# Performance work log

Hardware: AMD Instinct MI355X
Metric: run time of the kernel (lower is better)

## Reference

```python
import math
import jax
import jax.numpy as jnp
from jax import lax
import numpy as np

D_MODEL = 1024
BATCH = 2
SEQ = 8192
DEPTH = 4

GRID_W = 64
CTX_LEN = 256
N_MOD = 9
N_NORMS = 6
D_FF = 2816
MACARON_W = 0.5
NORM_EPS = 1e-6
NEG_INF = -1e30

HY_CH = 256
HY_ORDER = 2
HY_EMB = 33
HY_FILT = 64
HY_SHORT = 3
HY_TARGET = 1e-2
HY_FAST = 0.3
HY_SLOW = 1.5

RW_HEADS = 6
RW_HD = 64
RW_W = RW_HEADS * RW_HD
RW_DECAY_LORA = 64
RW_AAA_LORA = 64
RW_GATE_LORA = 128
RW_GN_EPS = 64e-5
ROPE_BASE = 10000.0

NA_HEADS = 6
NA_HD = 64
NA_W = NA_HEADS * NA_HD
WIN_ROWS = 8
WIN_COLS = 16
COL_BLOCK = 16
COL_BAND = 32

MIX_W = HY_CH + RW_W + NA_W
HY_IN = (HY_ORDER + 1) * HY_CH
RW_IN = 3 * RW_W + 2 * RW_DECAY_LORA + 2 * RW_AAA_LORA + RW_GATE_LORA
NA_IN = 3 * NA_W
IN_W = HY_IN + RW_IN + NA_IN


def rmsnorm(x, g):
    xf = x.astype(jnp.float32)
    y = xf * lax.rsqrt(jnp.mean(xf * xf, axis=-1, keepdims=True) + NORM_EPS)
    return (y * g.astype(jnp.float32)).astype(x.dtype)


def modulate(x, shift, scale):
    return x * (1 + scale) + shift


def swiglu(u, w_gu, w_dn):
    gate, up = jnp.split(u @ w_gu, 2, axis=-1)
    return (jax.nn.silu(gate) * up) @ w_dn


def ffn_sublayer(h, shift, scale, gate, g_pre, g_post, w_gu, w_dn):
    u = modulate(rmsnorm(h, g_pre), shift, scale)
    return h + MACARON_W * gate * rmsnorm(swiglu(u, w_gu, w_dn), g_post)


def centred_depthwise_conv(x, w, b):
    k = w.shape[0]
    half = k // 2
    L = x.shape[1]
    xp = jnp.pad(x, ((0, 0), (half, half), (0, 0)))
    return sum(xp[:, j:j + L] * w[j] for j in range(k)) + b


def neighbour_tokens(x):
    xp = jnp.pad(x, ((0, 0), (1, 1), (0, 0)))
    return xp[:, :-2], xp[:, 2:]


def axial_rope_tables(L, hd):
    nf = hd // 4
    t = jnp.arange(L)
    row = (t // GRID_W).astype(jnp.float32)
    col = (t % GRID_W).astype(jnp.float32)
    inv = ROPE_BASE ** (-jnp.arange(nf, dtype=jnp.float32) / nf)
    ang_r = row[:, None] * inv
    ang_c = col[:, None] * inv
    ang = jnp.concatenate([ang_r, ang_r, ang_c, ang_c], axis=-1)
    return jnp.cos(ang), jnp.sin(ang)


def apply_rope(x, cos, sin):
    sh = x.shape
    L, hd = cos.shape
    xa = x.reshape(sh[:-1] + (2, 2, hd // 4))
    rot = jnp.stack([-xa[..., 1, :], xa[..., 0, :]], axis=-2).reshape(sh)
    bshape = (1, L) + (1,) * (x.ndim - 3) + (hd,)
    return (x * cos.reshape(bshape) + rot * sin.reshape(bshape)).astype(x.dtype)


def hyena_filters(L, w1, b1, w2, b2, w3, freq):
    f32 = jnp.float32
    t = jnp.linspace(0.0, 1.0, L, dtype=f32)[:, None]
    bands = (HY_EMB - 1) // 2
    ang = 2.0 * math.pi * jnp.arange(L, dtype=f32)[:, None] / L
    fr = jnp.linspace(1e-4, bands - 1, bands, dtype=f32)[None, :]
    z = jnp.concatenate([t, jnp.cos(fr * ang), -jnp.sin(fr * ang)], axis=-1)
    fq = freq.astype(f32)
    h = jnp.sin(fq * (z @ w1.astype(f32) + b1.astype(f32)))
    h = jnp.sin(fq * (h @ w2.astype(f32) + b2.astype(f32)))
    h = (h @ w3.astype(f32)).reshape(L, HY_ORDER, 2, HY_CH)
    deltas = jnp.abs(jnp.linspace(math.log(HY_TARGET) / HY_SLOW, math.log(HY_TARGET) / HY_FAST, HY_CH, dtype=f32))
    return h * jnp.exp(-t * deltas)[:, None, None, :]


def bidir_long_conv(u, h_fwd, h_bwd, bias):
    L = u.shape[1]
    n = 2 * L
    k = jnp.concatenate([h_fwd, jnp.zeros_like(h_fwd[:1]), h_bwd[:0:-1]], axis=0)
    uf = u.astype(jnp.float32)
    y = jnp.fft.irfft(jnp.fft.rfft(uf, n=n, axis=1) * jnp.fft.rfft(k, n=n, axis=0)[None], n=n, axis=1)[:, :L]
    return (y + uf * bias.astype(jnp.float32)).astype(u.dtype)


def hyena_mixer(p, conv_w, conv_b, filters, bias):
    v, *gates = jnp.split(centred_depthwise_conv(p, conv_w, conv_b), HY_ORDER + 1, axis=-1)
    z = v
    for o, gate in enumerate(gates):
        z = gate * bidir_long_conv(z, filters[:, o, 0], filters[:, o, 1], bias[o])
    return z


def l2_normalize(x):
    xf = x.astype(jnp.float32)
    n = jnp.sqrt(jnp.sum(xf * xf, axis=-1, keepdims=True))
    return (xf / jnp.maximum(n, 1e-12)).astype(x.dtype)


def rwkv_inputs(p, mu, w0, w2, a0, a2, g2, k_k, k_a, rope_cs):
    B, L, _ = p.shape
    prev, nxt = neighbour_tokens(p)
    xs = p + mu[0] * (prev - p) + mu[1] * (nxt - p)
    i1 = 3 * RW_W + 2 * RW_DECAY_LORA
    r, k, v, wd, ad, gd = jnp.split(xs, [RW_W, 2 * RW_W, 3 * RW_W, i1, i1 + 2 * RW_AAA_LORA], axis=-1)
    heads = lambda t: t.reshape(t.shape[:-1] + (RW_HEADS, RW_HD))
    g = jax.nn.sigmoid(gd) @ g2
    wd = jnp.tanh(wd.reshape(B, L, 2, RW_DECAY_LORA))
    logw = -jax.nn.softplus(-(w0 + jnp.einsum('bldr,drc->bldc', wd, w2))) - 0.5
    decay = jnp.exp(-jnp.exp(logw.astype(jnp.float32)))
    a = jax.nn.sigmoid(a0 + jnp.einsum('bldr,drc->bldc', ad.reshape(B, L, 2, RW_AAA_LORA), a2))
    kk = l2_normalize(heads(k * k_k))
    k_dir = heads(k[:, :, None] * (1 + (a - 1) * k_a))
    b = kk[:, :, None] * heads(a)
    r, v = heads(r), heads(v)
    r_s, kk_s, k_s, b_s = r, kk, k_dir, b
    if rope_cs is not None:
        r_s, kk_s, k_s, b_s = (apply_rope(t, rope_cs[0], rope_cs[1]) for t in (r, kk, k_dir, b))
    return (r_s, heads(decay), k_s, v, -kk_s, b_s), (r, k_dir, v, g)


def wkv7_scan(state0, scan_in, d, reverse, emit):
    r, decay, k, v, a, b = scan_in
    seq = tuple(jnp.moveaxis(t.astype(jnp.float32), 1, 0) for t in (r, decay[:, :, d], k[:, :, d], v, a, b[:, :, d]))

    def step(S, inp):
        r_t, w_t, k_t, v_t, a_t, b_t = inp
        sa = jnp.einsum('bhij,bhj->bhi', S, a_t)
        S = S * w_t[:, :, None, :] + sa[..., None] * b_t[:, :, None, :] + v_t[..., None] * k_t[:, :, None, :]
        return S, (jnp.einsum('bhij,bhj->bhi', S, r_t) if emit else None)

    S, ys = lax.scan(step, state0, seq, reverse=reverse)
    return S, (jnp.moveaxis(ys, 0, 1) if emit else None)


def rwkv_output(y_f, y_b, out_in, r_k, ln_w, ln_b):
    r, k_dir, v, g = out_in
    B, L = y_f.shape[:2]
    y = y_f + y_b
    mean = jnp.mean(y, axis=-1, keepdims=True)
    var = jnp.mean(jnp.square(y - mean), axis=-1, keepdims=True)
    y = ((y - mean) * lax.rsqrt(var + RW_GN_EPS)).reshape(B, L, RW_W) * ln_w + ln_b
    bonus = jnp.sum(r[:, :, None] * k_dir * r_k, axis=(2, 4))[..., None] * v
    return (y.astype(g.dtype) + bonus.reshape(B, L, RW_W)) * g


def natten_column_tables():
    ncb = GRID_W // COL_BLOCK
    qcols = np.arange(GRID_W).reshape(ncb, COL_BLOCK)
    win0 = np.clip(qcols - WIN_COLS // 2, 0, GRID_W - WIN_COLS)
    band0 = np.clip(np.arange(ncb) * COL_BLOCK - WIN_COLS // 2, 0, GRID_W - COL_BAND)
    band_cols = band0[:, None] + np.arange(COL_BAND)
    kc = band_cols[:, None, :]
    valid = (kc >= win0[..., None]) & (kc < win0[..., None] + WIN_COLS)
    col_off = np.clip(kc - qcols[..., None] + WIN_COLS - 1, 0, 2 * WIN_COLS - 2)
    return band_cols, valid, col_off


def natten_latent(q, k, v, k_ctx, v_ctx, rpb):
    B, L = q.shape[:2]
    rows = L // GRID_W
    kr = min(WIN_ROWS, rows)
    ncb = GRID_W // COL_BLOCK
    band_cols, valid, col_off = natten_column_tables()
    valid = jnp.asarray(valid)
    grid = lambda t: t.reshape(B, rows, GRID_W, NA_HEADS, NA_HD)
    qg, kg, vg = grid(q), grid(k), grid(v)
    scale = NA_HD ** -0.5
    n_loc = kr * COL_BAND

    def row_block(i):
        start = jnp.clip(i - WIN_ROWS // 2, 0, rows - kr)
        q_i = lax.dynamic_index_in_dim(qg, i, axis=1, keepdims=False).reshape(B, ncb, COL_BLOCK, NA_HEADS, NA_HD)
        k_i = jnp.take(lax.dynamic_slice_in_dim(kg, start, kr, axis=1), band_cols, axis=2)
        v_i = jnp.take(lax.dynamic_slice_in_dim(vg, start, kr, axis=1), band_cols, axis=2)
        row_off = start + jnp.arange(kr) - i + WIN_ROWS - 1
        bias = jnp.transpose(rpb[:, row_off][:, :, col_off], (0, 2, 3, 1, 4))
        s_loc = jnp.einsum('bnqhd,brnkhd->bhnqrk', q_i, k_i).astype(jnp.float32) * scale + bias.astype(jnp.float32)
        s_loc = jnp.where(valid[:, :, None, :], s_loc, NEG_INF)
        s_ctx = jnp.einsum('bnqhd,bchd->bhnqc', q_i, k_ctx).astype(jnp.float32) * scale
        s = jnp.concatenate([s_loc.reshape(B, NA_HEADS, ncb, COL_BLOCK, n_loc), s_ctx], axis=-1)
        p = jax.nn.softmax(s, axis=-1).astype(v.dtype)
        p_loc = p[..., :n_loc].reshape(B, NA_HEADS, ncb, COL_BLOCK, kr, COL_BAND)
        o = jnp.einsum('bhnqrk,brnkhd->bnqhd', p_loc, v_i) + jnp.einsum('bhnqc,bchd->bnqhd', p[..., n_loc:], v_ctx)
        return o.reshape(B, GRID_W, NA_W)

    out = lax.map(row_block, jnp.arange(rows))
    return jnp.moveaxis(out, 0, 1).reshape(B, L, NA_W)


def context_attention(q, k, v):
    B, Lc = q.shape[:2]
    s = jnp.einsum('bqhd,bkhd->bhqk', q, k).astype(jnp.float32) * NA_HD ** -0.5
    p = jax.nn.softmax(s, axis=-1).astype(v.dtype)
    return jnp.einsum('bhqk,bkhd->bqhd', p, v).reshape(B, Lc, NA_W)


# ... rest of the reference not shown
```

## Files before the change

### kernel.hip

```cpp
#include <hip/hip_runtime.h>
#include <hip/hip_cooperative_groups.h>
#include <cstdio>
namespace cg = cooperative_groups;
__device__ __forceinline__ int otid() { int t = threadIdx.x; asm volatile("" : "+v"(t)); return t; }
namespace pg8 {
#define PG8_LAS __attribute__((address_space(3)))
typedef unsigned short bf16_t;
typedef short bf16x8 __attribute__((ext_vector_type(8)));
typedef float f32x4 __attribute__((ext_vector_type(4)));
typedef unsigned u32x4 __attribute__((ext_vector_type(4)));
constexpr int BM = 256, BK = 64, HALF = 128, HTB = HALF * BK * 2  , STAGE_BYTES = 8 * HTB, NXCD = 8, WGM = 8;

__host__ __device__ __forceinline__ int lds_byte(int r, int c) { const int st = (r >> 4) * 2 + (c >> 5), rr = r & 15, cc = c & 31, ob = rr * 64 + cc * 2; return st * 1024 + (ob ^ (((ob >> 9) & 1) << 5)); }
__host__ __device__ __forceinline__ void stage_rc(int b, int& R, int& C) { const int st = b / 1024, sb = b % 1024, swz = sb ^ (((sb >> 9) & 1) << 5); R = (st >> 1) * 16 + swz / 64; C = (st & 1) * 32 + (swz % 64) / 2; }
__host__ __device__ __forceinline__ int perm32(int rho) { const int n = rho >> 4, i = rho & 15; return 8 * (i >> 2) + 4 * n + (i & 3); }

struct Unit { int pm, pn, kt0, nkt; };
struct Gemm { const bf16_t* A; const bf16_t* Bt; int M, N, K; };
struct StaticOrder {
    int nM, nN, nwg, G, c;
    __host__ __device__ void init(int M, int N, int G_, int c_) { nM = M / BM; nN = N / BM; nwg = nM * nN; G = G_; c = c_; }
    __host__ __device__ bool next(int i, Unit& u) const {
        const long L = (long)i * G + c; if (L >= nwg) return false;
        int wgid = (int)L; { const int q = nwg / NXCD, r = nwg % NXCD, xcd = wgid % NXCD, off = wgid / NXCD; wgid = (xcd < r ? xcd * (q + 1) : r * (q + 1) + (xcd - r) * q) + off; }
// ... 681 lines not shown
        float m = -3.0e38f, lsum = 0.f;
        int b;
        if (row < TL) { b = row >> 13; const int t = row & (SEQ - 1), i = t >> 6, col = t & 63;
            const int start = min(max(i - 4, 0), 120), win0 = min(max(col - 8, 0), 48);
            for (int r = 0; r < 8; ++r) for (int kc = win0; kc < win0 + 16; ++kc) {
                const float bias = rpb[(h * 15 + (start + r - i + 7)) * 31 + (kc - col + 15)];
                natt_key(PNA, (size_t)b * SEQ + (start + r) * 64 + kc, hoff, q, bias, m, lsum, o); }
        } else b = (row - TL) >> 8;
        for (int c = 0; c < CTX; ++c) natt_key(PNA, (size_t)TL + b * CTX + c, hoff, q, 0.f, m, lsum, o);
        const float il = 1.0f / lsum;
#pragma unroll
        for (int j8 = 0; j8 < 2; ++j8) { u32x4 w; w.x = cvt_pk_bf16(o[j8 * 8 + 0] * il, o[j8 * 8 + 1] * il); w.y = cvt_pk_bf16(o[j8 * 8 + 2] * il, o[j8 * 8 + 3] * il);
            w.z = cvt_pk_bf16(o[j8 * 8 + 4] * il, o[j8 * 8 + 5] * il); w.w = cvt_pk_bf16(o[j8 * 8 + 6] * il, o[j8 * 8 + 7] * il);
            *(u32x4*)(MIX + (size_t)row * D + 640 + hoff + j8 * 8) = w; }
    }
}

__device__ __forceinline__ void vt_tile(const Params& P, int tile, unsigned short* tl  ) {
    const int tid = otid();
    const bf16_t* PNA = (const bf16_t*)(P.ws + WS_PNA);
    int h, tok0; bf16_t* dst; int ldt;
    if (tile < NB * 128 * 6) { h = tile % 6; const int sb = tile / 6; const int b = sb >> 7, blk = sb & 127; tok0 = b * SEQ + blk * 64; dst = (bf16_t*)(P.ws + WS_VTL) + ((size_t)(b * 6 + h) * 64) * SEQ + blk * 64; ldt = SEQ; }
    else { const int tt = tile - NB * 128 * 6; h = tt % 6; const int sb = tt / 6; const int b = sb >> 2, blk = sb & 3; tok0 = TL + b * CTX + blk * 64; dst = (bf16_t*)(P.ws + WS_VTC) + ((size_t)(b * 6 + h) * 64) * CTX + blk * 64; ldt = CTX; }
    { const int tok = tid >> 3, seg = tid & 7; const u32x4 v = *(const u32x4*)(PNA + (size_t)(tok0 + tok) * NA_IN + 768 + h * 64 + seg * 8);
      unsigned* w = (unsigned*)(tl + tok * 72 + seg * 8); w[0] = v.x; w[1] = v.y; w[2] = v.z; w[3] = v.w; }
    __syncthreads();
    { const int hd = tid >> 3, ts = tid & 7; unsigned short e[8];
#pragma unroll
      for (int k = 0; k < 8; ++k) e[k] = tl[(ts * 8 + k) * 72 + hd];
      u32x4 w; w.x = (unsigned)e[0] | ((unsigned)e[1] << 16); w.y = (unsigned)e[2] | ((unsigned)e[3] << 16); w.z = (unsigned)e[4] | ((unsigned)e[5] << 16); w.w = (unsigned)e[6] | ((unsigned)e[7] << 16);
      *(u32x4*)(dst + (size_t)hd * ldt + ts * 8) = w; }
    __syncthreads();
}
constexpr int NAT_LAT_TASKS = NB * 128 * 4 * 6, NAT_CTX_TASKS = NB * 16 * 6, NAT_TASKS = NAT_LAT_TASKS + NAT_CTX_TASKS;
__device__ __forceinline__ void natten_task(const Params& P, int l, int task) {
    using pg8::bf16x8;
    const int lane = otid() & 63, fr = lane & 15, fq = lane >> 4;
    const bf16_t* PNA = (const bf16_t*)(P.ws + WS_PNA); bf16_t* MIX = (bf16_t*)(P.ws + WS_U);
    const bool lat = task < NAT_LAT_TASKS;
    int b, h, i = 0, n = 0, qtok0;
    if (lat) { h = task % 6; const int r = task / 6; n = r & 3; i = (r >> 2) & 127; b = r >> 9; qtok0 = b * SEQ + i * 64 + 16 * n; }
    else { const int tt = task - NAT_LAT_TASKS; h = tt % 6; const int qb = (tt / 6) & 15; b = tt / 96; qtok0 = TL + b * CTX + 16 * qb; }
    const int start = min(max(i - 4, 0), 120), band0 = min(max(16 * n - 8, 0), 32);
    const int col = 16 * n + fr, win0 = min(max(col - 8, 0), 48);
    bf16x8 bq[2];
#pragma unroll
    for (int kh = 0; kh < 2; ++kh) bq[kh] = *(const bf16x8*)(PNA + (size_t)(qtok0 + fr) * NA_IN + h * 64 + kh * 32 + fq * 8);
    f32x4 sc[32];
    if (lat) {
#pragma unroll
        for (int t = 0; t < 16; ++t) { const int tok0 = b * SEQ + (start + (t >> 1)) * 64 + band0 + 16 * (t & 1);
            const bf16_t* kp = PNA + (size_t)(tok0 + fr) * NA_IN + 384 + h * 64 + fq * 8;
            const bf16x8 k0 = *(const bf16x8*)kp, k1 = *(const bf16x8*)(kp + 32);
            f32x4 a = (f32x4){0.f, 0.f, 0.f, 0.f};
            a = __builtin_amdgcn_mfma_f32_16x16x32_bf16(k0, bq[0], a, 0, 0, 0); a = __builtin_amdgcn_mfma_f32_16x16x32_bf16(k1, bq[1], a, 0, 0, 0);
            sc[t] = a; if ((t & 3) == 3) asm volatile("" ::: "memory"); }
    } else {
#pragma unroll
        for (int t = 0; t < 16; ++t) sc[t] = (f32x4){-3.0e38f, -3.0e38f, -3.0e38f, -3.0e38f};
    }
#pragma unroll
    for (int t = 16; t < 32; ++t) { const int tok0 = TL + b * CTX + 16 * (t - 16);
        const bf16_t* kp = PNA + (size_t)(tok0 + fr) * NA_IN + 384 + h * 64 + fq * 8;
        const bf16x8 k0 = *(const bf16x8*)kp, k1 = *(const bf16x8*)(kp + 32);
        f32x4 a = (f32x4){0.f, 0.f, 0.f, 0.f};
        a = __builtin_amdgcn_mfma_f32_16x16x32_bf16(k0, bq[0], a, 0, 0, 0); a = __builtin_amdgcn_mfma_f32_16x16x32_bf16(k1, bq[1], a, 0, 0, 0);
        sc[t] = a * 0.125f; if ((t & 3) == 3) asm volatile("" ::: "memory"); }
    if (lat) { const float* rpb = P.in[I_RPB] + ((size_t)l * 6 + h) * 15 * 31;
#pragma unroll
        for (int t = 0; t < 16; ++t) { const int ro = start + (t >> 1) - i + 7; const int kc0 = band0 + 16 * (t & 1) + fq * 4;
#pragma unroll
            for (int j = 0; j < 4; ++j) { const int kc = kc0 + j; const bool ok = kc >= win0 && kc < win0 + 16; const int co = min(max(kc - col + 15, 0), 30);
                const float bias = rpb[ro * 31 + co]; sc[t][j] = ok ? sc[t][j] * 0.125f + bias : -3.0e38f; } } }
    float mx = -3.0e38f;
#pragma unroll
    for (int t = 0; t < 32; ++t) mx = fmaxf(mx, fmaxf(fmaxf(sc[t][0], sc[t][1]), fmaxf(sc[t][2], sc[t][3])));
    mx = fmaxf(mx, __shfl_xor(mx, 16)); mx = fmaxf(mx, __shfl_xor(mx, 32));
    float sum = 0.f;
#pragma unroll
    for (int t = 0; t < 32; ++t) {
#pragma unroll
        for (int j = 0; j < 4; ++j) { const float p = __expf(sc[t][j] - mx); sc[t][j] = p; sum += p; } }
    sum += __shfl_xor(sum, 16); sum += __shfl_xor(sum, 32);
    const float inv = 1.0f / sum;
    f32x4 ot[4];
#pragma unroll
    for (int q = 0; q < 4; ++q) ot[q] = (f32x4){0.f, 0.f, 0.f, 0.f};
    const bf16_t* VTL = (const bf16_t*)(P.ws + WS_VTL) + ((size_t)(b * 6 + h) * 64) * SEQ; const bf16_t* VTC = (const bf16_t*)(P.ws + WS_VTC) + ((size_t)(b * 6 + h) * 64) * CTX;
    if (lat) {
#pragma unroll
        for (int m = 0; m < 8; ++m) { const int tk = (start + m) * 64 + band0 + fq * 4;
            u32x4 pw; pw.x = cvt_pk_bf16(sc[2 * m][0], sc[2 * m][1]); pw.y = cvt_pk_bf16(sc[2 * m][2], sc[2 * m][3]); pw.z = cvt_pk_bf16(sc[2 * m + 1][0], sc[2 * m + 1][1]); pw.w = cvt_pk_bf16(sc[2 * m + 1][2], sc[2 * m + 1][3]);
            const bf16x8 pb = __builtin_bit_cast(bf16x8, pw);
#pragma unroll
            for (int q = 0; q < 4; ++q) { const bf16_t* vp = VTL + (size_t)(q * 16 + fr) * SEQ + tk; const u32x2 v0 = *(const u32x2*)vp, v1 = *(const u32x2*)(vp + 16);
                u32x4 vw; vw.x = v0.x; vw.y = v0.y; vw.z = v1.x; vw.w = v1.y;
                ot[q] = __builtin_amdgcn_mfma_f32_16x16x32_bf16(__builtin_bit_cast(bf16x8, vw), pb, ot[q], 0, 0, 0); }
            if (m & 1) asm volatile("" ::: "memory"); }
    }
#pragma unroll
    for (int m = 0; m < 8; ++m) { const int tk = 32 * m + fq * 4;
        u32x4 pw; pw.x = cvt_pk_bf16(sc[16 + 2 * m][0], sc[16 + 2 * m][1]); pw.y = cvt_pk_bf16(sc[16 + 2 * m][2], sc[16 + 2 * m][3]); pw.z = cvt_pk_bf16(sc[17 + 2 * m][0], sc[17 + 2 * m][1]); pw.w = cvt_pk_bf16(sc[17 + 2 * m][2], sc[17 + 2 * m][3]);
        const bf16x8 pb = __builtin_bit_cast(bf16x8, pw);
#pragma unroll
        for (int q = 0; q < 4; ++q) { const bf16_t* vp = VTC + (size_t)(q * 16 + fr) * CTX + tk; const u32x2 v0 = *(const u32x2*)vp, v1 = *(const u32x2*)(vp + 16);
            u32x4 vw; vw.x = v0.x; vw.y = v0.y; vw.z = v1.x; vw.w = v1.y;
            ot[q] = __builtin_amdgcn_mfma_f32_16x16x32_bf16(__builtin_bit_cast(bf16x8, vw), pb, ot[q], 0, 0, 0); }
        if (m & 1) asm volatile("" ::: "memory"); }
#pragma unroll
    for (int q = 0; q < 4; ++q) { u32x2 w; w.x = cvt_pk_bf16(ot[q][0] * inv, ot[q][1] * inv); w.y = cvt_pk_bf16(ot[q][2] * inv, ot[q][3] * inv);
        *(u32x2*)(MIX + (size_t)(qtok0 + fr) * D + 640 + h * 64 + q * 16 + fq * 4) = w; }
}

__device__ __forceinline__ void fft_fwd(float2* X) {
#pragma unroll 1
    for (int lq = 12; lq >= 0; lq -= 2) { const int q = 1 << lq; const float rq = 1.0f / (float)(4 * q);
        for (int j = otid(); j < NFFT / 4; j += NTHR) { const int lo = j & (q - 1), base = ((j >> lq) << (lq + 2)) | lo;
            const float2 x0 = X[base], x1 = X[base + q], x2 = X[base + 2 * q], x3 = X[base + 3 * q];
            const float fr = (float)lo * rq; const float c = __builtin_amdgcn_cosf(fr), s = __builtin_amdgcn_sinf(fr), c2 = c * c - s * s, s2 = 2.f * c * s;
            const float a0x = x0.x + x2.x, a0y = x0.y + x2.y, dx = x0.x - x2.x, dy = x0.y - x2.y;
            const float a2x = dx * c + dy * s, a2y = dy * c - dx * s;
            const float a1x = x1.x + x3.x, a1y = x1.y + x3.y, ex = x1.x - x3.x, ey = x1.y - x3.y;
            const float mx = ex * c + ey * s, my = ey * c - ex * s;
            const float a3x = my, a3y = -mx;
            const float fx = a0x - a1x, fy = a0y - a1y, gx = a2x - a3x, gy = a2y - a3y;
            X[base] = make_float2(a0x + a1x, a0y + a1y); X[base + q] = make_float2(fx * c2 + fy * s2, fy * c2 - fx * s2);
            X[base + 2 * q] = make_float2(a2x + a3x, a2y + a3y); X[base + 3 * q] = make_float2(gx * c2 + gy * s2, gy * c2 - gx * s2); }
        __syncthreads(); }
}
__device__ __forceinline__ void fft_inv(float2* X) {
#pragma unroll 1
    for (int lq = 0; lq <= 12; lq += 2) { const int q = 1 << lq; const float rq = 1.0f / (float)(4 * q);
        for (int j = otid(); j < NFFT / 4; j += NTHR) { const int lo = j & (q - 1), base = ((j >> lq) << (lq + 2)) | lo;
            const float2 y0 = X[base], y1 = X[base + q], y2 = X[base + 2 * q], y3 = X[base + 3 * q];
            const float fr = (float)lo * rq; const float c = __builtin_amdgcn_cosf(fr), s = __builtin_amdgcn_sinf(fr), c2 = c * c - s * s, s2 = 2.f * c * s;
            const float tx = y1.x * c2 - y1.y * s2, ty = y1.x * s2 + y1.y * c2;
            const float a0x = y0.x + tx, a0y = y0.y + ty, a1x = y0.x - tx, a1y = y0.y - ty;
            const float ux = y3.x * c2 - y3.y * s2, uy = y3.x * s2 + y3.y * c2;
            const float a2x = y2.x + ux, a2y = y2.y + uy, a3x = y2.x - ux, a3y = y2.y - uy;
            const float vx = a2x * c - a2y * s, vy = a2x * s + a2y * c;
            const float mx = a3x * c - a3y * s, my = a3x * s + a3y * c;
            const float wx = -my, wy = mx;
            X[base] = make_float2(a0x + vx, a0y + vy); X[base + 2 * q] = make_float2(a0x - vx, a0y - vy);
            X[base + q] = make_float2(a1x + wx, a1y + wy); X[base + 3 * q] = make_float2(a1x - wx, a1y - wy); }
        __syncthreads(); }
}
__device__ __forceinline__ float hy_delta(int c) { const float lo = -4.605170185988091f / 1.5f, hi = -4.605170185988091f / 0.3f; return fabsf(lo + (float)c * ((hi - lo) / 255.0f)); }
__device__ __forceinline__ float hy_short(const bf16_t* PHYT, const float* cw, const float* cb, int row, int col) {
    bool hp, hn; row_nbrs(row, hp, hn);
    const bf16_t* p = PHYT + (size_t)col * T + row;
    float v = cb[col] + cw[HY_IN + col] * bf2f(p[0]);
    if (hp) v += cw[col] * bf2f(p[-1]);
    if (hn) v += cw[2 * HY_IN + col] * bf2f(p[1]);
    return v;
}
struct HyTap { float w0, w1, w2, b; };
__device__ __forceinline__ HyTap hy_tap(const float* cw, const float* cb, int col) { HyTap t; t.w0 = cw[col]; t.w1 = cw[HY_IN + col]; t.w2 = cw[2 * HY_IN + col]; t.b = cb[col]; return t; }
__device__ __forceinline__ float hy_lat(const bf16_t* colp, int b, int n, const HyTap t) {
    const bf16_t* p = colp + b * SEQ + n;
    const float xm = bf2f(p[n > 0 ? -1 : 0]), x0 = bf2f(p[0]), xp = bf2f(p[n < SEQ - 1 ? 1 : 0]);
    return t.b + t.w1 * x0 + (n > 0 ? t.w0 * xm : 0.f) + (n < SEQ - 1 ? t.w2 * xp : 0.f);
}
__device__ __forceinline__ void hy_spec_task(const Params& P, int l, int c, float2* X) {
    const int tid = otid();
    const bf16_t* f0 = (const bf16_t*)(P.ws + WS_FILT) + (size_t)c * SEQ; const bf16_t* b0 = f0 + (size_t)256 * SEQ; const bf16_t* f1 = f0 + (size_t)512 * SEQ; const bf16_t* b1 = f0 + (size_t)768 * SEQ;
    for (int n = tid; n < SEQ; n += NTHR) {
        X[n] = make_float2(bf2f(f0[n]), bf2f(f1[n]));
        if (n > 0) X[NFFT - n] = make_float2(bf2f(b0[n]), bf2f(b1[n])); else X[SEQ] = make_float2(0.f, 0.f); }
    __syncthreads();
    fft_fwd(X);
    float2* spec = (float2*)(P.ws + WS_SPEC) + (size_t)c * NFFT;
    for (int i = tid; i < NFFT; i += NTHR) spec[i] = X[i];
    __syncthreads();
}
__device__ __forceinline__ void hy_conv_core(const Params& P, int o, int c, float2* X) {
    fft_fwd(X);
    const float2* spec = (const float2*)(P.ws + WS_SPEC) + (size_t)c * NFFT;
    for (int i = otid(); i < NFFT; i += NTHR) {
        const unsigned f = __brev((unsigned)i) >> 18;
        const unsigned ip = __brev(((unsigned)NFFT - f) & (unsigned)(NFFT - 1)) >> 18;
        const float2 a = X[i], w = spec[i], w2 = spec[ip];
        const float kx = o == 0 ? 0.5f * (w.x + w2.x) : 0.5f * (w.y + w2.y), ky = o == 0 ? 0.5f * (w.y - w2.y) : -0.5f * (w.x - w2.x);
        X[i] = make_float2(a.x * kx - a.y * ky, a.x * ky + a.y * kx); }
    __syncthreads();
    fft_inv(X);
}
__device__ __forceinline__ void hy_task1(const Params& P, int l, int c, float2* X, float* ex) {
    const int tid = otid();
    const bf16_t* PHY = (const bf16_t*)(P.ws + WS_PHY); const float* cw = P.in[I_HCW] + (size_t)l * 3 * HY_IN; const float* cb = P.in[I_HCB] + (size_t)l * HY_IN;
    const float bias0 = P.in[I_HBIAS][(size_t)l * 2 * HYC + c], bias1 = P.in[I_HBIAS][(size_t)l * 2 * HYC + HYC + c];
    const HyTap tv = hy_tap(cw, cb, c), tg1 = hy_tap(cw, cb, HYC + c); const bf16_t* colv = PHY + (size_t)c * T; const bf16_t* colg1 = PHY + (size_t)(HYC + c) * T;
#pragma unroll 4
    for (int n = tid; n < SEQ; n += NTHR) { X[n] = make_float2(hy_lat(colv, 0, n, tv), hy_lat(colv, 1, n, tv)); X[SEQ + n] = make_float2(0.f, 0.f); }
    __syncthreads();
    hy_conv_core(P, 0, c, X);
    float* Z1 = (float*)(P.ws + WS_Z1) + (size_t)c * NB * SEQ;
#pragma unroll 4
    for (int n = tid; n < SEQ; n += NTHR) { const float2 y = X[n];
        const float v0 = hy_lat(colv, 0, n, tv), v1 = hy_lat(colv, 1, n, tv), g0 = hy_lat(colg1, 0, n, tg1), g1 = hy_lat(colg1, 1, n, tg1);
        Z1[n] = g0 * (y.x + bias0 * v0); Z1[SEQ + n] = g1 * (y.y + bias0 * v1); }
    __syncthreads();
    float* f = (float*)X;
    float* vv = f, *x1 = f + 512, *x2 = f + 1024, *hf = f + 1536  , *z1 = f + 2560;
    const bf16_t* fc = (const bf16_t*)(P.ws + WS_FILTC);
    { const int b = tid >> 8, t = tid & 255, row = TL + b * CTX + t;
      vv[tid] = hy_short(PHY, cw, cb, row, c); x1[tid] = hy_short(PHY, cw, cb, row, HYC + c); x2[tid] = hy_short(PHY, cw, cb, row, 2 * HYC + c);
      for (int q = tid; q < 1024; q += NTHR) { const int od = q >> 8, n = q & 255; hf[q] = bf2f(fc[(size_t)(od * 256 + c) * CTX + n]); } }
    __syncthreads();
    { const int b = tid >> 8, t = tid & 255; float y = bias0 * vv[tid];
      for (int s = 0; s <= t; ++s) y += hf[t - s] * vv[b * 256 + s];
      for (int s = t + 1; s < CTX; ++s) y += hf[256 + s - t] * vv[b * 256 + s];
      z1[tid] = x1[tid] * y; }
    __syncthreads();
    { const int b = tid >> 8, t = tid & 255; float y = bias1 * z1[tid];
      for (int s = 0; s <= t; ++s) y += hf[512 + t - s] * z1[b * 256 + s];
      for (int s = t + 1; s < CTX; ++s) y += hf[768 + s - t] * z1[b * 256 + s];
      bf16_t* MIX = (bf16_t*)(P.ws + WS_U); MIX[(size_t)(TL + b * CTX + t) * D + c] = f2bf(x2[tid] * y); }
    __syncthreads();
}
__device__ __forceinline__ void hy_task2(const Params& P, int l, int c, float2* X) {
    const int tid = otid();
    const bf16_t* PHY = (const bf16_t*)(P.ws + WS_PHY); const float* cw = P.in[I_HCW] + (size_t)l * 3 * HY_IN; const float* cb = P.in[I_HCB] + (size_t)l * HY_IN;
    const float bias1 = P.in[I_HBIAS][(size_t)l * 2 * HYC + HYC + c];
    const float* Z1 = (const float*)(P.ws + WS_Z1) + (size_t)c * NB * SEQ; float* Z1w = (float*)(P.ws + WS_Z1) + (size_t)c * NB * SEQ;
    for (int n = tid; n < SEQ; n += NTHR) { X[n] = make_float2(Z1[n], Z1[SEQ + n]); X[SEQ + n] = make_float2(0.f, 0.f); }
    __syncthreads();
    hy_conv_core(P, 1, c, X);
    bf16_t* MIX = (bf16_t*)(P.ws + WS_U);
    const HyTap tg2 = hy_tap(cw, cb, 2 * HYC + c); const bf16_t* colg2 = PHY + (size_t)(2 * HYC + c) * T;
#pragma unroll 4
    for (int n = tid; n < SEQ; n += NTHR) { const float2 y = X[n];
        const float g0 = hy_lat(colg2, 0, n, tg2), g1 = hy_lat(colg2, 1, n, tg2);
        Z1w[n] = g0 * (y.x + bias1 * Z1[n]); Z1w[SEQ + n] = g1 * (y.y + bias1 * Z1[SEQ + n]); }
    __syncthreads();
}

constexpr int SEGC = 256, NSEG = 33, SCH = 4;
typedef float f32x2v __attribute__((ext_vector_type(2)));
template <bool IDENT>
__device__ __forceinline__ void scan_seg(const Params& P, int chain, int g, float* ring_  ) {
    const ldsfp ring = vlds(ring_);
    const int lane = otid() & 63;
    const int d = chain & 1, h = (chain >> 1) % 6, b = chain / 12;
    const float* DEC = (const float*)(P.ws + WS_DECAY) + (size_t)d * T * 384; const bf16_t* KKS = (const bf16_t*)(P.ws + WS_KKS); const bf16_t* RS = (const bf16_t*)(P.ws + WS_RS);
    const bf16_t* VS = (const bf16_t*)(P.ws + WS_VS); const bf16_t* KS = (const bf16_t*)(P.ws + WS_KS) + (size_t)d * T * 384; const bf16_t* BS = (const bf16_t*)(P.ws + WS_BS) + (size_t)d * T * 384;
    float* YD = (float*)(P.ws + WS_YDIR) + (size_t)d * T * 384;
    bf16_t* E = (bf16_t*)(P.ws + WS_E) + (size_t)chain * SEQ * 64;
    const int step0 = g == 0 ? 0 : CTX + (g - 1) * SEGC;
    f32x2v S0[32], S1[32];
#pragma unroll
    for (int j = 0; j < 32; ++j) { S0[j] = (f32x2v){0.f, 0.f}; S1[j] = (f32x2v){(2 * j == lane) ? 1.f : 0.f, (2 * j + 1 == lane) ? 1.f : 0.f}; }
    float pw[SCH], pa[SCH], pb[SCH], pk[SCH], pr[SCH], pv[SCH]; int po[SCH];
#pragma unroll
    for (int s = 0; s < SCH; ++s) { const int o = scan_row(b, d, step0 + s) * 384 + h * 64 + lane; po[s] = o;
        pw[s] = DEC[o]; pa[s] = bf2f(KKS[o]); pb[s] = bf2f(BS[o]); pk[s] = bf2f(KS[o]); pr[s] = bf2f(RS[o]); pv[s] = bf2f(VS[o]); }
    for (int c = 0; c < SEGC / SCH; ++c) {
        float cv[SCH]; int co[SCH];
        asm volatile("s_waitcnt lgkmcnt(0)" ::: "memory");
#pragma unroll
        for (int s = 0; s < SCH; ++s) { const ldsfp sv = ring + s * 320; sv[lane] = pw[s]; sv[64 + lane] = pa[s]; sv[128 + lane] = pb[s]; sv[192 + lane] = pk[s]; sv[256 + lane] = pr[s]; cv[s] = pv[s]; co[s] = po[s]; }
        asm volatile("s_waitcnt lgkmcnt(0)" ::: "memory");
        if (c + 1 < SEGC / SCH) {
#pragma unroll
            for (int s = 0; s < SCH; ++s) { const int o = scan_row(b, d, step0 + (c + 1) * SCH + s) * 384 + h * 64 + lane; po[s] = o;
                pw[s] = DEC[o]; pa[s] = bf2f(KKS[o]); pb[s] = bf2f(BS[o]); pk[s] = bf2f(KS[o]); pr[s] = bf2f(RS[o]); pv[s] = bf2f(VS[o]); } }
#pragma unroll
        for (int s = 0; s < SCH; ++s) { const ldsfp sv = ring + s * 320;
            f32x2v sa2 = (f32x2v){0.f, 0.f}, sb2 = (f32x2v){0.f, 0.f}, sa3 = sa2, sb3 = sa2;
#pragma unroll
            for (int hb = 0; hb < 2; ++hb) { f32x4 A[8];
#pragma unroll
                for (int i = 0; i < 8; ++i) A[i] = *(const LAS f32x4*)(sv + 64 + hb * 32 + 4 * i);
                __builtin_amdgcn_sched_barrier(0);
#pragma unroll
                for (int i = 0; i < 8; ++i) { const int jj = hb * 16 + 2 * i; const f32x2v alo = (f32x2v){A[i].x, A[i].y}, ahi = (f32x2v){A[i].z, A[i].w};
                    sa2 += S0[jj] * alo; sa3 += S0[jj + 1] * ahi;
                    if (IDENT) { sb2 += S1[jj] * alo; sb3 += S1[jj + 1] * ahi; } }
                __builtin_amdgcn_sched_barrier(0); }
            const float sa = (sa2.x + sa2.y) + (sa3.x + sa3.y), sb = (sb2.x + sb2.y) + (sb3.x + sb3.y);
            const f32x2v saa = (f32x2v){sa, sa}, sbb = (f32x2v){sb, sb}, vv = (f32x2v){cv[s], cv[s]};
            f32x2v y2 = (f32x2v){0.f, 0.f}, y3 = y2, e2 = y2, e3 = y2;
#pragma unroll
            for (int ch = 0; ch < 8; ++ch) { f32x4 W[2], Bq[2], K[2], R[2];
#pragma unroll
                for (int i = 0; i < 2; ++i) { const int j = ch * 8 + 4 * i; W[i] = *(const LAS f32x4*)(sv + j); Bq[i] = *(const LAS f32x4*)(sv + 128 + j); K[i] = *(const LAS f32x4*)(sv + 192 + j); R[i] = *(const LAS f32x4*)(sv + 256 + j); }
                __builtin_amdgcn_sched_barrier(0);
#pragma unroll
                for (int i = 0; i < 2; ++i) { const int jj = ch * 4 + 2 * i;
                    const f32x2v wlo = (f32x2v){W[i].x, W[i].y}, whi = (f32x2v){W[i].z, W[i].w}, blo = (f32x2v){Bq[i].x, Bq[i].y}, bhi = (f32x2v){Bq[i].z, Bq[i].w};
                    const f32x2v klo = (f32x2v){K[i].x, K[i].y}, khi = (f32x2v){K[i].z, K[i].w}, rlo = (f32x2v){R[i].x, R[i].y}, rhi = (f32x2v){R[i].z, R[i].w};
                    S0[jj] = S0[jj] * wlo + saa * blo + vv * klo; y2 += S0[jj] * rlo;
                    S0[jj + 1] = S0[jj + 1] * whi + saa * bhi + vv * khi; y3 += S0[jj + 1] * rhi;
                    if (IDENT) { S1[jj] = S1[jj] * wlo + sbb * blo; e2 += S1[jj] * rlo; S1[jj + 1] = S1[jj + 1] * whi + sbb * bhi; e3 += S1[jj + 1] * rhi; } }
                __builtin_amdgcn_sched_barrier(0); }
            YD[co[s]] = (y2.x + y2.y) + (y3.x + y3.y);
            if (IDENT) { const int tl = d ? (SEQ - 1 - (step0 - CTX + c * SCH + s)) : (step0 - CTX + c * SCH + s); E[(size_t)tl * 64 + lane] = f2bf((e2.x + e2.y) + (e3.x + e3.y)); }
        }
    }
    float* ZP = (float*)(P.ws + WS_ZP) + ((size_t)chain * NSEG + g) * 2 * 4096;
#pragma unroll
    for (int j = 0; j < 32; j += 2) { *(float4*)(ZP + lane * 64 + 2 * j) = make_float4(S0[j].x, S0[j].y, S0[j + 1].x, S0[j + 1].y);
        if (IDENT) *(float4*)(ZP + 4096 + lane * 64 + 2 * j) = make_float4(S1[j].x, S1[j].y, S1[j + 1].x, S1[j + 1].y); }
}
__device__ __forceinline__ void scan_combine(const Params& P, int chain, float* lds) {
    const int tid = otid(); const int i = tid >> 3, j0 = (tid & 7) * 8;
    float* Sl = lds;
    float* Pl = lds + 64 * 65;
    float* ZPc = (float*)(P.ws + WS_ZP) + (size_t)chain * NSEG * 2 * 4096;
    float sn[8];
#pragma unroll
    for (int q = 0; q < 8; ++q) sn[q] = ZPc[i * 64 + j0 + q];
    for (int g = 1; g < NSEG - 1; ++g) {
        __syncthreads();
#pragma unroll
        for (int q = 0; q < 8; ++q) Sl[i * 65 + j0 + q] = sn[q];
        const float* Pg = ZPc + (size_t)g * 2 * 4096 + 4096;
#pragma unroll
        for (int q = 0; q < 8; ++q) Pl[tid * 8 + q] = Pg[tid * 8 + q];
        float* Zg = ZPc + (size_t)g * 2 * 4096;
#pragma unroll
        for (int q = 0; q < 8; ++q) sn[q] = Zg[i * 64 + j0 + q];
        __syncthreads();
        for (int m = 0; m < 64; ++m) { const float sv = Sl[i * 65 + m]; const float4 p0 = *(const float4*)(Pl + m * 64 + j0), p1 = *(const float4*)(Pl + m * 64 + j0 + 4);
            sn[0] += sv * p0.x; sn[1] += sv * p0.y; sn[2] += sv * p0.z; sn[3] += sv * p0.w; sn[4] += sv * p1.x; sn[5] += sv * p1.y; sn[6] += sv * p1.z; sn[7] += sv * p1.w; }
#pragma unroll
        for (int q = 0; q < 8; ++q) Zg[i * 64 + j0 + q] = sn[q];
    }
    __syncthreads();
}

__device__ __forceinline__ void rwkv_out_fin(const Params& P, int row, int c, float y, float lnw, float lnb, float bon, float vs, float gt) {
    bf16_t* MIX = (bf16_t*)(P.ws + WS_U);
    const float mean = wsum(y) * (1.0f / 64.0f); const float dv = y - mean; const float var = wsum(dv * dv) * (1.0f / 64.0f);
    const float yn = dv * rsqrtf(var + 64e-5f) * lnw + lnb;
    MIX[(size_t)row * D + 256 + c] = f2bf((yn + bon * vs) * gt);
}
__device__ __forceinline__ void ph_rwkvout(const Params& P, int l, float* ldsf) {
    using pg8::bf16x8;
    const int tid = otid(), lane = tid & 63, fr = lane & 15, fq = lane >> 4, wv = tid >> 6, gw = blockIdx.x * NWAVE + wv, nw = gridDim.x * NWAVE;
    const float* YD = (const float*)(P.ws + WS_YDIR); const bf16_t* VS = (const bf16_t*)(P.ws + WS_VS); const bf16_t* GT = (const bf16_t*)(P.ws + WS_GATE); const float* BON = (const float*)(P.ws + WS_BONUS);
    bf16_t* MIX = (bf16_t*)(P.ws + WS_U);
    for (int it = gw; it < NB * 6 * 32 * 4; it += nw) {
        const int sub = it & 3, q = (it >> 2) & 31, h = (it >> 7) % 6, b = it / (128 * 6);
        const int t0 = q * 256 + sub * 64;
        f32x4 acc[4][4];
#pragma unroll
        for (int mt = 0; mt < 4; ++mt)
#pragma unroll
            for (int nt = 0; nt < 4; ++nt) acc[mt][nt] = (f32x4){0.f, 0.f, 0.f, 0.f};
#pragma unroll
        for (int dir = 0; dir < 2; ++dir) { const int ch = b * 12 + h * 2 + dir, slot = dir ? (31 - q) : q;
            const float* Sp = (const float*)(P.ws + WS_ZP) + ((size_t)ch * NSEG + slot) * 2 * 4096;
            const bf16_t* Ep = (const bf16_t*)(P.ws + WS_E) + ((size_t)ch * SEQ + t0) * 64;
#pragma unroll
            for (int ks = 0; ks < 2; ++ks) { bf16x8 bop[4];
#pragma unroll
                for (int nt = 0; nt < 4; ++nt) { const float* sp = Sp + (nt * 16 + fr) * 64 + ks * 32 + fq * 8; const float4 s0 = *(const float4*)sp, s1 = *(const float4*)(sp + 4);
                    u32x4 w; w.x = cvt_pk_bf16(s0.x, s0.y); w.y = cvt_pk_bf16(s0.z, s0.w); w.z = cvt_pk_bf16(s1.x, s1.y); w.w = cvt_pk_bf16(s1.z, s1.w); bop[nt] = __builtin_bit_cast(bf16x8, w); }
#pragma unroll
                for (int mt = 0; mt < 4; ++mt) { const bf16x8 a = *(const bf16x8*)(Ep + (size_t)(mt * 16 + fr) * 64 + ks * 32 + fq * 8);
#pragma unroll
                    for (int nt = 0; nt < 4; ++nt) acc[mt][nt] = __builtin_amdgcn_mfma_f32_16x16x32_bf16(a, bop[nt], acc[mt][nt], 0, 0, 0); } } }
        float lnw[4], lnb[4];
#pragma unroll
        for (int nt = 0; nt < 4; ++nt) { lnw[nt] = P.in[I_LNW][l * RWW + h * 64 + nt * 16 + fr]; lnb[nt] = P.in[I_LNB][l * RWW + h * 64 + nt * 16 + fr]; }
#pragma unroll
        for (int mt = 0; mt < 4; ++mt)
#pragma unroll
            for (int rg = 0; rg < 4; ++rg) { const int row = b * SEQ + t0 + mt * 16 + fq * 4 + rg; const size_t o = (size_t)row * 384 + h * 64 + fr;
                float y[4], vs[4], gt[4]; const float bon = BON[(size_t)row * 6 + h];
#pragma unroll
                for (int nt = 0; nt < 4; ++nt) { y[nt] = YD[o + nt * 16] + YD[(size_t)T * 384 + o + nt * 16] + acc[mt][nt][rg]; vs[nt] = bf2f(VS[o + nt * 16]); gt[nt] = bf2f(GT[o + nt * 16]); }
                float sm = (y[0] + y[1]) + (y[2] + y[3]);
                sm += __shfl_xor(sm, 1); sm += __shfl_xor(sm, 2); sm += __shfl_xor(sm, 4); sm += __shfl_xor(sm, 8);
                const float mean = sm * (1.0f / 64.0f);
                float vr = 0.f;
#pragma unroll
                for (int nt = 0; nt < 4; ++nt) { y[nt] -= mean; vr += y[nt] * y[nt]; }
                vr += __shfl_xor(vr, 1); vr += __shfl_xor(vr, 2); vr += __shfl_xor(vr, 4); vr += __shfl_xor(vr, 8);
                const float rstd = rsqrtf(vr * (1.0f / 64.0f) + 64e-5f);
#pragma unroll
                for (int nt = 0; nt < 4; ++nt) MIX[(size_t)row * D + 256 + h * 64 + nt * 16 + fr] = f2bf((y[nt] * rstd * lnw[nt] + lnb[nt] + bon * vs[nt]) * gt[nt]);
                if (rg & 1) asm volatile("" ::: "memory"); }
    }
    for (int it = gw; it < TC * 6; it += nw) { const int row = TL + it / 6, h = it % 6, c = h * 64 + lane; const size_t o = (size_t)row * 384 + c;
        rwkv_out_fin(P, row, c, YD[o] + YD[(size_t)T * 384 + o], P.in[I_LNW][l * RWW + c], P.in[I_LNB][l * RWW + c], BON[(size_t)row * 6 + h], bf2f(VS[o]), bf2f(GT[o])); }
}

__device__ __forceinline__ void zt_tile(const Params& P, int tile, float* tl  ) {
    const int tid = otid(); const int c0 = (tile & 3) * 64, t0 = (tile >> 2) * 64;
    const float* Z = (const float*)(P.ws + WS_Z1); bf16_t* MIX = (bf16_t*)(P.ws + WS_U);
    { const int cc = tid >> 3, sg = (tid & 7) * 8; const float* src = Z + (size_t)(c0 + cc) * TL + t0 + sg; const float4 a = *(const float4*)src, b = *(const float4*)(src + 4);
      tl[cc * 65 + sg + 0] = a.x; tl[cc * 65 + sg + 1] = a.y; tl[cc * 65 + sg + 2] = a.z; tl[cc * 65 + sg + 3] = a.w; tl[cc * 65 + sg + 4] = b.x; tl[cc * 65 + sg + 5] = b.y; tl[cc * 65 + sg + 6] = b.z; tl[cc * 65 + sg + 7] = b.w; }
    __syncthreads();
    { const int tk = tid >> 3, cs = (tid & 7) * 8;
      u32x4 w; w.x = cvt_pk_bf16(tl[(cs + 0) * 65 + tk], tl[(cs + 1) * 65 + tk]); w.y = cvt_pk_bf16(tl[(cs + 2) * 65 + tk], tl[(cs + 3) * 65 + tk]);
      w.z = cvt_pk_bf16(tl[(cs + 4) * 65 + tk], tl[(cs + 5) * 65 + tk]); w.w = cvt_pk_bf16(tl[(cs + 6) * 65 + tk], tl[(cs + 7) * 65 + tk]);
      *(u32x4*)(MIX + (size_t)(t0 + tk) * D + c0 + cs) = w; }
    __syncthreads();
}
typedef const __attribute__((address_space(4))) Params* KParamsPtr;
__device__ __forceinline__ const Params* fresh_params() { KParamsPtr q = (KParamsPtr)__builtin_amdgcn_kernarg_segment_ptr(); asm volatile("" : "+s"(q)); return (const Params*)q; }
__global__ void __launch_bounds__(NTHR, 2) fwd_megakernel(Params P_unused, int ph_lo, int ph_hi) {
    extern __shared__ __attribute__((aligned(16))) unsigned char smem[];
    cg::grid_group grid = cg::this_grid();
    LAS unsigned char* lds3 = (LAS unsigned char*)smem;
    float* ldsf = (float*)smem; float2* X = (float2*)smem; float* ex = (float*)(smem + LDS_MAIN);
    { volatile LAS unsigned* st = (volatile LAS unsigned*)(lds3 + LDS_MAIN + 4096); if (threadIdx.x == 0) { st[0] = 0u; st[1] = 0u; } }
    __syncthreads();
    XcdBarrier xbar = xcd_barrier_post((unsigned*)(((const Params*)fresh_params())->ws + WS_BAR), (volatile LAS unsigned*)(lds3 + LDS_MAIN + 4096));
    int ph = 0;
#ifndef REP_GEMM
#define REP_GEMM 1
#endif
#ifndef REP_SCAN
#define REP_SCAN 1
#endif
#ifndef REP_MISC
#define REP_MISC 1
#endif
#ifndef REP_HY
#define REP_HY 1
#endif
#define PHASE_BEGIN if (ph >= ph_lo && ph < ph_hi) { const Params& P = *fresh_params(); unsigned char* ws = P.ws; (void)ws;
#ifndef REP_SYNC
#define REP_SYNC 1
#endif
#define PHASE_END   if (ph + 1 < ph_hi) { for (int rs_ = 0; rs_ < REP_SYNC; ++rs_) { if (ph == 0) grid.sync(); else xcd_barrier(xbar); } } } ++ph;
    PHASE_BEGIN ph_modv(P, ldsf); PHASE_END
    for (int l = 0; l < DEPTH; ++l) {
        PHASE_BEGIN
            for (int rep_ = 0; rep_ < REP_MISC; ++rep_) ph_prep(P, l, ldsf);
            if (l == 0) ph_rowpass(P, 0, 0, 0, 0, 0.f, 0, 0, 0, 1, 1);
            else ph_rowpass(P, 1, l - 1, 8, 5, 0.5f, l, 0, 0, 1, 11);
        PHASE_END
        PHASE_BEGIN { EpiGU E{(bf16_t*)(ws + WS_ACT)}; for (int rep_ = 0; rep_ < REP_GEMM; ++rep_) run_gemm(lds3, (const bf16_t*)(ws + WS_U), (const bf16_t*)(ws + WS_WGU1), T, 2 * DFF, D, E); } PHASE_END
        PHASE_BEGIN { EpiF32 E{(bf16_t*)(ws + WS_Y), (float*)(ws + WS_YC)}; run_gemm_tail(lds3, (const bf16_t*)(ws + WS_ACT), (const bf16_t*)(ws + WS_WDN1), DFF, E); } PHASE_END
        PHASE_BEGIN ph_rowpass(P, 1, l, 2, 1, 0.5f, l, 2, 3, 4, 11); PHASE_END
        PHASE_BEGIN { EpiWin E{(bf16_t*)(ws + WS_PHY), (bf16_t*)(ws + WS_PRW), (bf16_t*)(ws + WS_PNA)}; for (int rep_ = 0; rep_ < REP_GEMM; ++rep_) run_gemm(lds3, (const bf16_t*)(ws + WS_U), (const bf16_t*)(ws + WS_WIN), T, INWP, D, E); } PHASE_END
        PHASE_BEGIN
            for (int rep_ = 0; rep_ < REP_MISC; ++rep_) { ph_loraprep(P, l);
            for (int it = blockIdx.x; it < NB * 128 * 6 + NB * 4 * 6; it += gridDim.x) vt_tile(P, it, (unsigned short*)smem); }
            for (int rep_ = 0; rep_ < REP_HY; ++rep_) for (int it = blockIdx.x; it < 256; it += gridDim.x) hy_spec_task(P, l, it, X);
        PHASE_END
        PHASE_BEGIN { EpiLora E{(bf16_t*)(ws + WS_LORAO), (bf16_t*)(ws + WS_GATE)};
            for (int rep_ = 0; rep_ < REP_GEMM; ++rep_) run_gemm(lds3, (const bf16_t*)(ws + WS_ALORA), (const bf16_t*)(ws + WS_WLORA), T, 2048, 384, E); } PHASE_END
        PHASE_BEGIN
            for (int rep_ = 0; rep_ < REP_MISC; ++rep_) ph_rwkvprep(P, l);
            for (int rep_ = 0; rep_ < REP_HY; ++rep_) for (int c = blockIdx.x; c < HYC; c += gridDim.x) hy_task1(P, l, c, X, ex);
        PHASE_END
        PHASE_BEGIN {
            const int wv = __builtin_amdgcn_readfirstlane(otid() >> 6);
            if (wv < 4) { const int k = wv * (int)gridDim.x + (int)blockIdx.x;
                if (k < 24 * NSEG) { const int chain = k / NSEG, g = k % NSEG; float* ring = ldsf + wv * (SCH * 320);
                    __builtin_amdgcn_s_setprio(3);
                    for (int rep_ = 0; rep_ < REP_SCAN; ++rep_) { if (g == 0) scan_seg<false>(P, chain, g, ring); else scan_seg<true>(P, chain, g, ring); }
                    __builtin_amdgcn_s_setprio(0); } }
            else for (int it = (wv - 4) * (int)gridDim.x + (int)blockIdx.x; it < NAT_TASKS; it += 4 * (int)gridDim.x) natten_task(P, l, it);
        } PHASE_END
        PHASE_BEGIN
            if (blockIdx.x < 24) scan_combine(P, blockIdx.x, ldsf);
            else for (int rep_ = 0; rep_ < REP_HY; ++rep_) for (int c = blockIdx.x - 24; c < HYC; c += gridDim.x - 24) hy_task2(P, l, c, X);
        PHASE_END
        PHASE_BEGIN for (int rep_ = 0; rep_ < REP_MISC; ++rep_) ph_rwkvout(P, l, ldsf);
            __syncthreads();
            for (int it = blockIdx.x; it < 4 * (TL / 64); it += gridDim.x) zt_tile(P, it, ldsf);
        PHASE_END
        PHASE_BEGIN { EpiF32 E{(bf16_t*)(ws + WS_Y), (float*)(ws + WS_YC)}; run_gemm_tail(lds3, (const bf16_t*)(ws + WS_U), (const bf16_t*)(ws + WS_WOUT), D, E); } PHASE_END
        PHASE_BEGIN ph_rowpass(P, 1, l, 5, 3, 1.0f, l, 4, 6, 7, 4); PHASE_END
        PHASE_BEGIN { EpiGU E{(bf16_t*)(ws + WS_ACT)}; for (int rep_ = 0; rep_ < REP_GEMM; ++rep_) run_gemm(lds3, (const bf16_t*)(ws + WS_U), (const bf16_t*)(ws + WS_WGU2), T, 2 * DFF, D, E); } PHASE_END
        PHASE_BEGIN { EpiF32 E{(bf16_t*)(ws + WS_Y), (float*)(ws + WS_YC)}; run_gemm_tail(lds3, (const bf16_t*)(ws + WS_ACT), (const bf16_t*)(ws + WS_WDN2), DFF, E); } PHASE_END
    }
    PHASE_BEGIN ph_rowpass(P, 2, DEPTH - 1, 8, 5, 0.5f, 0, 0, 0, 0, 11); PHASE_END
#undef PHASE_BEGIN
#undef PHASE_END
}
constexpr int N_PHASES = 1 + DEPTH * 15 + 1;

extern "C" void kernel_launch(void* const* d_in, const int* in_sizes, int n_in, void* d_out, int out_size, void* d_ws, size_t ws_size, hipStream_t stream) {
    static int grid = 0;
    if (grid == 0) {
        if (n_in != 34 || ws_size < WS_END) { fprintf(stderr, "kernel_launch: need 34 inputs and %zu bytes of workspace; got %d, %zu\n", (size_t)WS_END, n_in, ws_size); grid = -1; return; }
        int dev = 0, cus = 0, per_cu = 0;
        hipGetDevice(&dev); hipDeviceGetAttribute(&cus, hipDeviceAttributeMultiprocessorCount, dev);
        if (hipFuncSetAttribute((const void*)fwd_megakernel, hipFuncAttributeMaxDynamicSharedMemorySize, LDS_BYTES) != hipSuccess) { fprintf(stderr, "kernel_launch: hipFuncSetAttribute failed\n"); grid = -1; return; }
        if (hipOccupancyMaxActiveBlocksPerMultiprocessor(&per_cu, (const void*)fwd_megakernel, NTHR, LDS_BYTES) != hipSuccess || per_cu < 1) { fprintf(stderr, "kernel_launch: occupancy query says %d\n", per_cu); per_cu = 1; }
        (void)hipGetLastError();
        grid = cus;
    }
    if (grid < 0) return;
    if (hipMemsetAsync((char*)d_ws + WS_BAR, 0, (size_t)XCD_BAR_WORDS * 4, stream) != hipSuccess) { fprintf(stderr, "kernel_launch: memset of the barrier words failed\n"); return; }
    Params p{};
    for (int i = 0; i < 34; ++i) p.in[i] = (const float*)d_in[i];
    p.out = (float*)d_out; p.ws = (unsigned char*)d_ws;
#if MK_SPLIT
    for (int ph = 0; ph < N_PHASES; ++ph) { int lo = ph, hi = ph + 1; hipLaunchKernelGGL(fwd_megakernel, dim3(grid), dim3(NTHR), LDS_BYTES, stream, p, lo, hi); }
#else
    int lo = 0, hi = N_PHASES;
    void* args[] = {&p, &lo, &hi};
    hipError_t e = hipLaunchCooperativeKernel((const void*)fwd_megakernel, dim3(grid), dim3(NTHR), args, LDS_BYTES, stream);
    if (e != hipSuccess) fprintf(stderr, "cooperative launch failed: %s (grid %d)\n", hipGetErrorString(e), grid);
#endif
}
```

Before: 8.034 ms.

## Use MFMA f32 for scan segment combine with prefetch and rebalanced blocks

Rewrites the sequential segment-combine in the RWKV chunked scan so the 64x64 state-times-transition product runs on 32x32x2 f32 MFMA across four waves. The next segment's transition matrix and partial state are prefetched into registers while the current one is computed, and the carried state stays in accumulators between segments. The phase is also rebalanced: every block now shares the hyena task2 work, and the last 24 blocks additionally run scan_combine, so the combine no longer takes 24 blocks away from the hyena work. The risk is that those 24 blocks now do both jobs one after the other, which can lengthen this phase's critical path.

```diff
diff --git a/kernel.hip b/kernel.hip
--- a/kernel.hip
+++ b/kernel.hip
@@ -1007,29 +1007,44 @@
     for (int j = 0; j < 32; j += 2) { *(float4*)(ZP + lane * 64 + 2 * j) = make_float4(S0[j].x, S0[j].y, S0[j + 1].x, S0[j + 1].y);
         if (IDENT) *(float4*)(ZP + 4096 + lane * 64 + 2 * j) = make_float4(S1[j].x, S1[j].y, S1[j + 1].x, S1[j + 1].y); }
 }
+typedef float f32x16 __attribute__((ext_vector_type(16)));
 __device__ __forceinline__ void scan_combine(const Params& P, int chain, float* lds) {
-    const int tid = otid(); const int i = tid >> 3, j0 = (tid & 7) * 8;
-    float* Sl = lds;
-    float* Pl = lds + 64 * 65;
+    const int tid = otid(), lane = tid & 63, wv = tid >> 6, li = lane & 31, lh = lane >> 5;
+    const ldsfp Sl = vlds(lds);
+    const ldsfp Pl = Sl + 64 * 65;
     float* ZPc = (float*)(P.ws + WS_ZP) + (size_t)chain * NSEG * 2 * 4096;
-    float sn[8];
-#pragma unroll
-    for (int q = 0; q < 8; ++q) sn[q] = ZPc[i * 64 + j0 + q];
+    const int ti = (wv >> 1) & 1, tj = wv & 1;
+    float pn[8];
+#pragma unroll
+    for (int q = 0; q < 8; ++q) { pn[q] = ZPc[(size_t)2 * 4096 + 4096 + tid * 8 + q]; Sl[(tid >> 3) * 65 + (tid & 7) * 8 + q] = ZPc[tid * 8 + q]; }
+    f32x16 acc, zn;
+#pragma unroll
+    for (int r = 0; r < 16; ++r) { zn[r] = 0.f; acc[r] = 0.f; }
+    if (wv < 4) {
+#pragma unroll
+        for (int r = 0; r < 16; ++r) zn[r] = ZPc[(size_t)2 * 4096 + (32 * ti + (r & 3) + 8 * (r >> 2) + 4 * lh) * 64 + 32 * tj + li]; }
     for (int g = 1; g < NSEG - 1; ++g) {
         __syncthreads();
-#pragma unroll
-        for (int q = 0; q < 8; ++q) Sl[i * 65 + j0 + q] = sn[q];
-        const float* Pg = ZPc + (size_t)g * 2 * 4096 + 4096;
-#pragma unroll
-        for (int q = 0; q < 8; ++q) Pl[tid * 8 + q] = Pg[tid * 8 + q];
-        float* Zg = ZPc + (size_t)g * 2 * 4096;
-#pragma unroll
-        for (int q = 0; q < 8; ++q) sn[q] = Zg[i * 64 + j0 + q];
+        if (g > 1 && wv < 4) {
+#pragma unroll
+            for (int r = 0; r < 16; ++r) Sl[(32 * ti + (r & 3) + 8 * (r >> 2) + 4 * lh) * 65 + 32 * tj + li] = acc[r]; }
+#pragma unroll
+        for (int q = 0; q < 8; ++q) Pl[tid * 8 + q] = pn[q];
+        acc = zn;
+        if (g + 1 < NSEG - 1) { const float* nx = ZPc + (size_t)(g + 1) * 2 * 4096;
+#pragma unroll
+            for (int q = 0; q < 8; ++q) pn[q] = nx[4096 + tid * 8 + q];
+            if (wv < 4) {
+#pragma unroll
+                for (int r = 0; r < 16; ++r) zn[r] = nx[(32 * ti + (r & 3) + 8 * (r >> 2) + 4 * lh) * 64 + 32 * tj + li]; } }
         __syncthreads();
-        for (int m = 0; m < 64; ++m) { const float sv = Sl[i * 65 + m]; const float4 p0 = *(const float4*)(Pl + m * 64 + j0), p1 = *(const float4*)(Pl + m * 64 + j0 + 4);
-            sn[0] += sv * p0.x; sn[1] += sv * p0.y; sn[2] += sv * p0.z; sn[3] += sv * p0.w; sn[4] += sv * p1.x; sn[5] += sv * p1.y; sn[6] += sv * p1.z; sn[7] += sv * p1.w; }
-#pragma unroll
-        for (int q = 0; q < 8; ++q) Zg[i * 64 + j0 + q] = sn[q];
+        if (wv < 4) {
+#pragma unroll 8
+            for (int k0 = 0; k0 < 64; k0 += 2) { const float av = Sl[(32 * ti + li) * 65 + k0 + lh], bv = Pl[(k0 + lh) * 64 + 32 * tj + li];
+                acc = __builtin_amdgcn_mfma_f32_32x32x2f32(av, bv, acc, 0, 0, 0); }
+            float* Zg = ZPc + (size_t)g * 2 * 4096;
+#pragma unroll
+            for (int r = 0; r < 16; ++r) Zg[(32 * ti + (r & 3) + 8 * (r >> 2) + 4 * lh) * 64 + 32 * tj + li] = acc[r]; }
     }
     __syncthreads();
 }
@@ -1164,8 +1179,8 @@
             else for (int it = (wv - 4) * (int)gridDim.x + (int)blockIdx.x; it < NAT_TASKS; it += 4 * (int)gridDim.x) natten_task(P, l, it);
         } PHASE_END
         PHASE_BEGIN
-            if (blockIdx.x < 24) scan_combine(P, blockIdx.x, ldsf);
-            else for (int rep_ = 0; rep_ < REP_HY; ++rep_) for (int c = blockIdx.x - 24; c < HYC; c += gridDim.x - 24) hy_task2(P, l, c, X);
+            for (int rep_ = 0; rep_ < REP_HY; ++rep_) for (int c = blockIdx.x; c < HYC; c += gridDim.x) hy_task2(P, l, c, X);
+            if (blockIdx.x >= gridDim.x - 24) scan_combine(P, (int)(gridDim.x - 1 - blockIdx.x), ldsf);
         PHASE_END
         PHASE_BEGIN for (int rep_ = 0; rep_ < REP_MISC; ++rep_) ph_rwkvout(P, l, ldsf);
             __syncthreads();
```

After: 7.954 ms. About the same (-1.0%).
